# Kernel tuning notes

Measured on AMD Instinct MI355X. Metric: run time of the kernel, lower is better.

The kernel has to match this reference:

```python
"""Two layers of a hybrid decoder trunk with parallel gated token mixers.

Each layer (sandwich RMSNorm around both sub-layers):
  h   = RMSNorm_pre(x)
  z   = h @ W_in            one combined projection; columns split into
                            [gMLP u|v | diff-attn q|k|v | pool channels | 3 branch gates]
  yA  = chunked causal gMLP spatial gating   (4 groups x 128 ch, chunk 128)
  yB  = causal differential attention, NoPE  (4 heads, q/k 2x64, v 128)
  yC  = causal multi-scale pooling mixer     (4 groups x 128 ch, windows 2/4/8/16)
  m   = sum_i sigmoid(gate_i) * (y_i @ W_branch_i)   (each D_MODEL wide)
  x   = x + RMSNorm_post(m @ W_out)
  x   = x + RMSNorm_post(SwiGLU(RMSNorm_pre(x)))
Input x: (BATCH, SEQ, D_MODEL) float32. Output: (BATCH, SEQ, D_MODEL).
"""
import math
import jax, jax.numpy as jnp
from jax import lax
import numpy as np

D_MODEL = 1024
BATCH = 8
SEQ = 2048
DEPTH = 2

CHUNK = 128
A_GROUPS = 4
A_GROUP_DIM = 128
A_WIDTH = A_GROUPS * A_GROUP_DIM
B_HEADS = 4
B_HEAD_DIM = 64
B_VDIM = 2 * B_HEAD_DIM
B_WIDTH = B_HEADS * B_VDIM
Q_BLOCK = 128
C_WINDOWS = (2, 4, 8, 16)
C_GROUPS = len(C_WINDOWS)
C_GROUP_DIM = 128
C_WIDTH = C_GROUPS * C_GROUP_DIM
N_BRANCH = 3
BRANCH_WIDTH = 512
IN_A = 2 * A_WIDTH
IN_Q = B_HEADS * 2 * B_HEAD_DIM
IN_K = B_HEADS * 2 * B_HEAD_DIM
IN_V = B_WIDTH
IN_C = C_WIDTH
IN_G = N_BRANCH * D_MODEL
IN_TOTAL = IN_A + IN_Q + IN_K + IN_V + IN_C + IN_G
SPLITS = tuple(int(s) for s in np.cumsum([IN_A, IN_Q, IN_K, IN_V, IN_C]))
D_FF = -(-8 * D_MODEL // (3 * 256)) * 256
EPS = 1e-6


def rmsnorm(x, g):
    xf = x.astype(jnp.float32)
    y = xf * lax.rsqrt(jnp.mean(xf * xf, axis=-1, keepdims=True) + EPS)
    return (y * g.astype(jnp.float32)).astype(x.dtype)


def layernorm(x, g, b):
    xf = x.astype(jnp.float32)
    mu = jnp.mean(xf, axis=-1, keepdims=True)
    var = jnp.mean(jnp.square(xf - mu), axis=-1, keepdims=True)
    y = (xf - mu) * lax.rsqrt(var + EPS)
    return (y * g.astype(jnp.float32) + b.astype(jnp.float32)).astype(x.dtype)


def lambda_init_fn(layer_idx):
    return 0.8 - 0.6 * math.exp(-0.3 * layer_idx)


def gmlp_branch(za, vn_g, vn_b, w_s, b_s):
    bsz, s, _ = za.shape
    u, v = jnp.split(za, 2, axis=-1)
    v = layernorm(v, vn_g, vn_b)
    vc = v.reshape(bsz, s // CHUNK, CHUNK, A_GROUPS, A_GROUP_DIM)
    causal = jnp.tril(jnp.ones((CHUNK, CHUNK), dtype=bool))
    ws = jnp.where(causal[None], w_s, jnp.zeros_like(w_s))
    mixed = jnp.einsum('gts,bcsgd->bctgd', ws, vc) + b_s.T[None, None, :, :, None]
    return u * mixed.reshape(bsz, s, A_WIDTH)


def diff_attention(q, k, v, lq1, lk1, lq2, lk2, subln_g, lambda_init):
    bsz, s, _ = q.shape
    q = q.reshape(bsz, s, B_HEADS, 2, B_HEAD_DIM)
    k = k.reshape(bsz, s, B_HEADS, 2, B_HEAD_DIM)
    v = v.reshape(bsz, s, B_HEADS, B_VDIM)
    f32 = jnp.float32
    lam = (jnp.exp(jnp.sum(lq1.astype(f32) * lk1.astype(f32)))
           - jnp.exp(jnp.sum(lq2.astype(f32) * lk2.astype(f32))) + lambda_init)
    scale = B_HEAD_DIM ** -0.5
    nb = s // Q_BLOCK
    qb = jnp.moveaxis(q.reshape(bsz, nb, Q_BLOCK, B_HEADS, 2, B_HEAD_DIM), 1, 0)
    kpos = jnp.arange(s)

    def block(args):
        qblk, i = args
        sc = jnp.einsum('bqhcd,bkhcd->bhcqk', qblk, k).astype(f32) * scale
        qpos = i * Q_BLOCK + jnp.arange(Q_BLOCK)
        mask = kpos[None, :] <= qpos[:, None]
        sc = jnp.where(mask, sc, -jnp.inf)
        p = jax.nn.softmax(sc, axis=-1)
        w = p[:, :, 0] - lam * p[:, :, 1]
        return jnp.einsum('bhqk,bkhe->bqhe', w.astype(v.dtype), v)

    out = lax.map(block, (qb, jnp.arange(nb)))
    out = jnp.moveaxis(out, 0, 1).reshape(bsz, s, B_HEADS, B_VDIM)
    out = rmsnorm(out, subln_g) * (1.0 - lambda_init)
    return out.reshape(bsz, s, B_WIDTH)


def pool_branch(p, w_pool, pool_scale):
    bsz, s, _ = p.shape
    pf = p.astype(jnp.float32)
    csum = jnp.concatenate([jnp.zeros((bsz, 1, C_WIDTH), jnp.float32),
                            lax.cumsum(pf, axis=1)], axis=1)
    t = jnp.arange(s)
    outs = []
    for g, w in enumerate(C_WINDOWS):
        sl = slice(g * C_GROUP_DIM, (g + 1) * C_GROUP_DIM)
        c = csum[..., sl]
        lo = jnp.take(c, jnp.maximum(t + 1 - w, 0), axis=1)
        cnt = jnp.minimum(t + 1, w).astype(jnp.float32)
        outs.append((c[:, 1:] - lo) / cnt[None, :, None] - pf[..., sl])
    pooled = jnp.stack(outs, axis=2).astype(p.dtype)
    y = jnp.einsum('bsgc,gcd->bsgd', pooled, w_pool).reshape(bsz, s, C_WIDTH)
    return y * pool_scale


def setup_inputs(seed: int = 0) -> dict:
    key = jax.random.key(seed)
    ks = jax.random.split(key, 24)
    f32 = jnp.float32
    nrm = lambda k, shape, scale: jax.random.normal(k, shape, f32) * scale
    gain = lambda k, shape: 1.0 + 0.05 * jax.random.normal(k, shape, f32)
    L = DEPTH
    return {
        "x": jax.random.normal(ks[0], (BATCH, SEQ, D_MODEL), f32),
        "norm_mix_pre": gain(ks[1], (L, D_MODEL)),
        "w_in": nrm(ks[2], (L, D_MODEL, IN_TOTAL), D_MODEL ** -0.5),
        "gmlp_norm_g": gain(ks[3], (L, A_WIDTH)),
        "gmlp_norm_b": nrm(ks[4], (L, A_WIDTH), 0.02),
        "gmlp_w_s": nrm(ks[5], (L, A_GROUPS, CHUNK, CHUNK), CHUNK ** -0.5),
        "gmlp_b_s": gain(ks[6], (L, A_GROUPS, CHUNK)),
        "lambda_q1": nrm(ks[7], (L, B_HEAD_DIM), 0.1),
        "lambda_k1": nrm(ks[8], (L, B_HEAD_DIM), 0.1),
        "lambda_q2": nrm(ks[9], (L, B_HEAD_DIM), 0.1),
        "lambda_k2": nrm(ks[10], (L, B_HEAD_DIM), 0.1),
        "diff_subln_g": gain(ks[11], (L, B_VDIM)),
        "pool_w": nrm(ks[12], (L, C_GROUPS, C_GROUP_DIM, C_GROUP_DIM), C_GROUP_DIM ** -0.5),
        "pool_scale": gain(ks[13], (L, C_WIDTH)),
        "w_branch": nrm(ks[14], (L, N_BRANCH, BRANCH_WIDTH, D_MODEL), BRANCH_WIDTH ** -0.5),
        "w_out": nrm(ks[15], (L, D_MODEL, D_MODEL), D_MODEL ** -0.5),
        "norm_mix_post": gain(ks[16], (L, D_MODEL)),
        "norm_ffn_pre": gain(ks[17], (L, D_MODEL)),
        "w_ffn_in": nrm(ks[18], (L, D_MODEL, 2 * D_FF), D_MODEL ** -0.5),
        "w_ffn_out": nrm(ks[19], (L, D_FF, D_MODEL), D_FF ** -0.5),
        "norm_ffn_post": gain(ks[20], (L, D_MODEL)),
    }


def reference(x, norm_mix_pre, w_in, gmlp_norm_g, gmlp_norm_b, gmlp_w_s, gmlp_b_s,
              lambda_q1, lambda_k1, lambda_q2, lambda_k2, diff_subln_g, pool_w,
              pool_scale, w_branch, w_out, norm_mix_post, norm_ffn_pre, w_ffn_in,
              w_ffn_out, norm_ffn_post):
    bsz, s, _ = x.shape
    for l in range(DEPTH):
        h = rmsnorm(x, norm_mix_pre[l])
        z = h @ w_in[l]
        za, zq, zk, zv, zc, zg = jnp.split(z, SPLITS, axis=-1)
        ya = gmlp_branch(jax.nn.gelu(za, approximate=False), gmlp_norm_g[l],
                         gmlp_norm_b[l], gmlp_w_s[l], gmlp_b_s[l])
        yb = diff_attention(zq, zk, zv, lambda_q1[l], lambda_k1[l], lambda_q2[l],
                            lambda_k2[l], diff_subln_g[l], lambda_init_fn(l))
        yc = pool_branch(zc, pool_w[l], pool_scale[l])
        ys = jnp.stack([ya, yb, yc], axis=2)
        up = jnp.einsum('bsnw,nwd->bsnd', ys, w_branch[l])
        gates = jax.nn.sigmoid(zg).reshape(bsz, s, N_BRANCH, D_MODEL)
        merged = jnp.sum(gates * up, axis=2)
        x = x + rmsnorm(merged @ w_out[l], norm_mix_post[l])
        h = rmsnorm(x, norm_ffn_pre[l])
        g, u = jnp.split(h @ w_ffn_in[l], 2, axis=-1)
        f = (jax.nn.silu(g) * u) @ w_ffn_out[l]
        x = x + rmsnorm(f, norm_ffn_post[l])
    return x
```

## Files before the change

kernel.hip:

```cpp
#include <hip/hip_runtime.h>
#include <hip/hip_cooperative_groups.h>
#include <cstdio>
#include <cstdint>
#include <cmath>
namespace cg = cooperative_groups;

typedef unsigned short bf16_t;
typedef short bf16x8 __attribute__((ext_vector_type(8)));
typedef float f32x4 __attribute__((ext_vector_type(4)));
typedef float f32x2 __attribute__((ext_vector_type(2)));
typedef unsigned u32x4 __attribute__((ext_vector_type(4)));
typedef unsigned u32x2 __attribute__((ext_vector_type(2)));
typedef int v4i_t __attribute__((ext_vector_type(4)));
typedef int v8i_t __attribute__((ext_vector_type(8)));

constexpr int NB = 8, SEQ = 2048, DM = 1024, MTOK = NB * SEQ;
constexpr int IN_TOTAL = 6144, DFF = 2816;
constexpr int NWAVES = 8, NTHR = 512;
constexpr float EPS = 1e-6f;
constexpr float C2 = 0.125f * 1.4426950408889634f;
constexpr int LDS_BYTES = 147456;

constexpr size_t MiB = 1u << 20;
constexpr size_t WS_W = 0;
// ... 38 lines not shown
    return v < 0.f ? m : v - m;
}
__device__ __forceinline__ float sigmoid1(float v) { return __builtin_amdgcn_rcpf(1.0f + __builtin_amdgcn_exp2f(v * -1.4426950408889634f)); }

struct Unit { int pm, pn, n; const bf16_t* A; const bf16_t* B; };
struct Gemm { int lda; int K; };
__host__ __device__ __forceinline__ int perm32(int rho) { const int n = rho >> 4, i = rho & 15; return 8 * (i >> 2) + 4 * n + (i & 3); }

constexpr int NXCD = 8, WGM = 4;
struct StaticOrder {
    int nM, nN, nwg, G, c; const bf16_t* A; const bf16_t* Bt; size_t atile, btile;
    __device__ void init(int M, int N, int G_, int c_, const bf16_t* A_, int lda, const bf16_t* Bt_, int K) { nM = M / 256; nN = N / 256; nwg = nM * nN; G = G_; c = c_; A = A_; Bt = Bt_; atile = (size_t)256 * lda; btile = (size_t)256 * K; }
    __device__ bool tile(int i, int& pm, int& pn) const {
        const long L = (long)i * G + c; if (L >= nwg) return false;
        int wgid = (int)L; { const int q = nwg / NXCD, r = nwg % NXCD, xcd = wgid % NXCD, off = wgid / NXCD; wgid = (xcd < r ? xcd * (q + 1) : r * (q + 1) + (xcd - r) * q) + off; }
        const int nig = WGM * nN, gid = wgid / nig, fm = gid * WGM, gsz = (nM - fm) < WGM ? (nM - fm) : WGM;
        pm = fm + ((wgid % nig) % gsz); pn = (wgid % nig) / gsz; return true;
    }
    __device__ bool next(int i, Unit& u) const { if (!tile(i, u.pm, u.pn)) return false; u.n = 0; u.A = A + u.pm * atile; u.B = Bt + u.pn * btile; return true; }
};
struct BranchOrder {
    StaticOrder so; const bf16_t* A0; const bf16_t* Bt; size_t bstride;
    __device__ bool next(int i, Unit& u) const {
        const int ti = i / 3, n = i - 3 * ti;
        if (!so.tile(ti, u.pm, u.pn)) return false;
        u.n = n; const size_t aoff = (size_t)(n > 0 ? 1 : 0) * ((WS_H - WS_ZA) / 2) + (size_t)(n > 1 ? 1 : 0) * 512;
        u.A = A0 + aoff + u.pm * so.atile; u.B = Bt + (size_t)n * bstride + u.pn * so.btile; return true;
    }
};

struct EpiIn {
    static constexpr bool PERM = true, AFTER_DRAIN = false, CHAIN = false, FP8 = false;
    bf16_t *ZA, *QKV, *ZC;
    __device__ __forceinline__ void operator()(const f32x4 (&acc)[2][2][4][2], const Unit& u, int wr, int wc, int fr, int fq) const {
        const int pn = u.pn; const int row0 = u.pm * 256 + wr * 64 + fr;
        bf16_t* base; int ldc, colt; bool act = false; float sc = 1.f;
        if (pn < 4) { base = ZA; ldc = 1024; colt = pn * 256; act = true; }
        else if (pn < 10) { base = QKV; ldc = 1536; colt = (pn - 4) * 256; if (pn < 6) sc = C2; }
        else { base = ZC; ldc = 512; colt = (pn - 10) * 256; }
        const int col0 = colt + wc * 32 + 8 * fq;
#pragma unroll
        for (int ai = 0; ai < 2; ++ai)
#pragma unroll
            for (int m = 0; m < 4; ++m) { bf16_t* rowp = base + (size_t)(row0 + ai * 128 + m * 16) * ldc + col0;
#pragma unroll
                for (int bj = 0; bj < 2; ++bj) { f32x4 v0 = acc[ai][bj][m][0], v1 = acc[ai][bj][m][1];
                    if (act) {
#pragma unroll
                        for (int e = 0; e < 4; ++e) { v0[e] = gelu1(v0[e]); v1[e] = gelu1(v1[e]); }
                    }
                    v0 = v0 * sc; v1 = v1 * sc;
                    u32x4 w; w.x = pk2(v0[0], v0[1]); w.y = pk2(v0[2], v0[3]); w.z = pk2(v1[0], v1[1]); w.w = pk2(v1[2], v1[3]);
                    *(u32x4*)(rowp + bj * 128) = w; } }
    }
};
struct EpiGate {
    static constexpr bool PERM = true, AFTER_DRAIN = false, CHAIN = false, FP8 = true;
    unsigned char* G8;
    __device__ __forceinline__ void operator()(const f32x4 (&acc)[2][2][4][2], const Unit& u, int wr, int wc, int fr, int fq) const {
        const int row0 = u.pm * 256 + wr * 64 + fr, col0 = u.pn * 256 + wc * 32 + 8 * fq;
#pragma unroll
        for (int ai = 0; ai < 2; ++ai)
#pragma unroll
            for (int m = 0; m < 4; ++m) { unsigned char* rowp = G8 + (size_t)(row0 + ai * 128 + m * 16) * 3072 + col0;
#pragma unroll
                for (int bj = 0; bj < 2; ++bj) { unsigned q[8];
#pragma unroll
                    for (int e = 0; e < 4; ++e) { q[e] = (unsigned)fminf(sigmoid1(acc[ai][bj][m][0][e] * (1.0f / WG8_SCALE)) * 256.0f, 255.0f); q[4 + e] = (unsigned)fminf(sigmoid1(acc[ai][bj][m][1][e] * (1.0f / WG8_SCALE)) * 256.0f, 255.0f); }
                    u32x2 w; w.x = q[0] | (q[1] << 8) | (q[2] << 16) | (q[3] << 24); w.y = q[4] | (q[5] << 8) | (q[6] << 16) | (q[7] << 24);
                    *(u32x2*)(rowp + bj * 128) = w; } }
    }
};
__device__ __forceinline__ void gate8(const u32x2 w, f32x4& g0, f32x4& g1) {
    g0 = (f32x4){(float)(w.x & 0xffu), (float)((w.x >> 8) & 0xffu), (float)((w.x >> 16) & 0xffu), (float)(w.x >> 24)};
    g1 = (f32x4){(float)(w.y & 0xffu), (float)((w.y >> 8) & 0xffu), (float)((w.y >> 16) & 0xffu), (float)(w.y >> 24)};
    g0 = g0 * (1.0f / 256.0f) + (0.5f / 256.0f); g1 = g1 * (1.0f / 256.0f) + (0.5f / 256.0f);
}
struct EpiBranch {
    static constexpr bool PERM = true, AFTER_DRAIN = false, CHAIN = true, FP8 = false;
    const unsigned char* G8; bf16_t* MG;
    __device__ __forceinline__ void operator()(f32x4 (&acc)[2][2][4][2], const Unit& u, int wr, int wc, int fr, int fq) const {
        const int n = u.n; const int row0 = u.pm * 256 + wr * 64 + fr, col0 = u.pn * 256 + wc * 32 + 8 * fq;
#pragma unroll
        for (int ai = 0; ai < 2; ++ai)
#pragma unroll
            for (int m = 0; m < 4; ++m) { const size_t row = (size_t)(row0 + ai * 128 + m * 16);
#pragma unroll
                for (int bj = 0; bj < 2; ++bj) { const int col = col0 + bj * 128;
                    const unsigned char* gp = G8 + row * 3072 + n * 1024 + col;
                    f32x4 g0, g1; gate8(*(const u32x2*)gp, g0, g1);
                    if (n < 2) { f32x4 h0, h1; gate8(*(const u32x2*)(gp + 1024), h0, h1);
#pragma unroll
                        for (int e = 0; e < 4; ++e) { g0[e] *= __builtin_amdgcn_rcpf(h0[e]); g1[e] *= __builtin_amdgcn_rcpf(h1[e]); }
                        acc[ai][bj][m][0] *= g0; acc[ai][bj][m][1] *= g1;
                    } else { const f32x4 v0 = acc[ai][bj][m][0] * g0, v1 = acc[ai][bj][m][1] * g1;
                        u32x4 w; w.x = pk2(v0[0], v0[1]); w.y = pk2(v0[2], v0[3]); w.z = pk2(v1[0], v1[1]); w.w = pk2(v1[2], v1[3]); *(u32x4*)(MG + row * 1024 + col) = w; } } }
    }
};
struct EpiF32 {
    static constexpr bool PERM = true, AFTER_DRAIN = false, CHAIN = false, FP8 = false;
    float* O;
    __device__ __forceinline__ void operator()(const f32x4 (&acc)[2][2][4][2], const Unit& u, int wr, int wc, int fr, int fq) const {
        const int row0 = u.pm * 256 + wr * 64 + fr, col0 = u.pn * 256 + wc * 32 + 8 * fq;
#pragma unroll
        for (int ai = 0; ai < 2; ++ai)
#pragma unroll
            for (int m = 0; m < 4; ++m) { float* rowp = O + (size_t)(row0 + ai * 128 + m * 16) * 1024 + col0;
#pragma unroll
                for (int bj = 0; bj < 2; ++bj) { *(f32x4*)(rowp + bj * 128) = acc[ai][bj][m][0]; *(f32x4*)(rowp + bj * 128 + 4) = acc[ai][bj][m][1]; } }
    }
};
struct EpiSwiglu {
    static constexpr bool PERM = true, AFTER_DRAIN = false, CHAIN = false, FP8 = false;
    bf16_t* F;
    __device__ __forceinline__ void operator()(const f32x4 (&acc)[2][2][4][2], const Unit& u, int wr, int wc, int fr, int fq) const {
        const int row0 = u.pm * 256 + wr * 64 + fr, col0 = u.pn * 128 + wc * 32 + 8 * fq;
#pragma unroll
        for (int ai = 0; ai < 2; ++ai)
#pragma unroll
            for (int m = 0; m < 4; ++m) { bf16_t* rowp = F + (size_t)(row0 + ai * 128 + m * 16) * DFF + col0;
                f32x4 v0, v1;
#pragma unroll
                for (int e = 0; e < 4; ++e) { const float g0 = acc[ai][0][m][0][e], g1 = acc[ai][0][m][1][e];
                    v0[e] = g0 * sigmoid1(g0) * acc[ai][1][m][0][e]; v1[e] = g1 * sigmoid1(g1) * acc[ai][1][m][1][e]; }
                u32x4 w; w.x = pk2(v0[0], v0[1]); w.y = pk2(v0[2], v0[3]); w.z = pk2(v1[0], v1[1]); w.w = pk2(v1[2], v1[3]);
                *(u32x4*)rowp = w; }
    }
};

#define EX_LAS __attribute__((address_space(3)))
struct PanelRms {
    unsigned long long* xbuf;
    __device__ __forceinline__ void run(const f32x4 (&v)[2][2][4][2], const Unit& u, int wr, int wc, int fr, int fq, EX_LAS unsigned char* lds, int wid, int lane) const {
        EX_LAS float* P = (EX_LAS float*)lds;
        EX_LAS float* S = (EX_LAS float*)(lds + 4096);
#pragma unroll
        for (int ai = 0; ai < 2; ++ai)
#pragma unroll
            for (int m = 0; m < 4; ++m) {
                float q = 0.f;
#pragma unroll
                for (int bj = 0; bj < 2; ++bj)
#pragma unroll
                    for (int n = 0; n < 2; ++n) { const f32x4 x = v[ai][bj][m][n]; q += (x[0] * x[0] + x[1] * x[1]) + (x[2] * x[2] + x[3] * x[3]); }
                q += __shfl_xor(q, 16); q += __shfl_xor(q, 32);
                if (fq == 0) P[(ai * 128 + wr * 64 + m * 16 + fr) * 4 + wc] = q;
            }
        asm volatile("s_waitcnt lgkmcnt(0)" ::: "memory"); __builtin_amdgcn_s_barrier(); asm volatile("" ::: "memory");
        const int row = wid * 32 + (lane & 31);
        if (lane < 32) {
            const float tot = (P[row * 4 + 0] + P[row * 4 + 1]) + (P[row * 4 + 2] + P[row * 4 + 3]);
            unsigned long long* slot = xbuf + (size_t)(u.pm * 256 + row) * 4;
            __hip_atomic_store(slot + u.pn, (1ull << 32) | (unsigned long long)__float_as_uint(tot), __ATOMIC_RELAXED, __HIP_MEMORY_SCOPE_AGENT);
            float ss = 0.f;
#pragma unroll
            for (int t = 0; t < 4; ++t) { unsigned long long w = 0ull;
#pragma unroll 1
                for (unsigned it = 0; it < (1u << 20); ++it) { w = __hip_atomic_load(slot + t, __ATOMIC_RELAXED, __HIP_MEMORY_SCOPE_AGENT); if ((w >> 32) != 0ull) break; __builtin_amdgcn_s_sleep(1); }
                ss += __uint_as_float((unsigned)w); }
            S[row] = 1.0f / sqrtf(ss * (1.0f / 1024.0f) + EPS);
        }
        asm volatile("s_waitcnt vmcnt(0) lgkmcnt(0)" ::: "memory"); __builtin_amdgcn_s_barrier(); asm volatile("" ::: "memory");
    }
};
template <bool BASE_BF>
struct EpiRmsRes {
    static constexpr bool PERM = true, AFTER_DRAIN = true, CHAIN = false, FP8 = false;
    const void* base; float* out_f32; bf16_t* out_bf; const float* gpost; const float* gnext; bf16_t* xn; unsigned char* xn8; PanelRms st1, st2; unsigned* wait_word; unsigned wait_val;
    __device__ __forceinline__ void operator()(const f32x4 (&)[2][2][4][2], const Unit&, int, int, int, int) const {}
    __device__ __forceinline__ void fused(f32x4 (&acc)[2][2][4][2], const Unit& u, int wr, int wc, int fr, int fq, EX_LAS unsigned char* lds, int wid, int lane) const {
        const EX_LAS float* S = (const EX_LAS float*)(lds + 4096);
        const int col0 = u.pn * 256 + wc * 32 + 8 * fq;
        if (wait_word && wid == 0) {
#pragma unroll 1
            for (unsigned it = 0; it < (1u << 21); ++it) { if ((unsigned)__builtin_amdgcn_readfirstlane(__hip_atomic_load(wait_word, __ATOMIC_RELAXED, __HIP_MEMORY_SCOPE_AGENT)) >= wait_val) break; __builtin_amdgcn_s_sleep(2); }
        }
        u32x4 preb[2][4][2]; f32x4 pref[4][2][2];
        if constexpr (BASE_BF) {
#pragma unroll
            for (int ai = 0; ai < 2; ++ai)
#pragma unroll
                for (int m = 0; m < 4; ++m) { const size_t off = (size_t)(u.pm * 256 + ai * 128 + wr * 64 + m * 16 + fr) * 1024 + col0;
#pragma unroll
                    for (int bj = 0; bj < 2; ++bj) preb[ai][m][bj] = *(const u32x4*)((const bf16_t*)base + off + bj * 128); }
        } else {
#pragma unroll
            for (int m = 0; m < 4; ++m) { const size_t off = (size_t)(u.pm * 256 + wr * 64 + m * 16 + fr) * 1024 + col0;
#pragma unroll
                for (int bj = 0; bj < 2; ++bj)
#pragma unroll
                    for (int n = 0; n < 2; ++n) pref[m][bj][n] = *(const f32x4*)((const float*)base + off + bj * 128 + n * 4); }
        }
        st1.run(acc, u, wr, wc, fr, fq, lds, wid, lane);
#pragma unroll
        for (int ai = 0; ai < 2; ++ai)
#pragma unroll
            for (int m = 0; m < 4; ++m) { const int r = ai * 128 + wr * 64 + m * 16 + fr; const float sr = S[r]; const size_t off = (size_t)(u.pm * 256 + r) * 1024 + col0;
#pragma unroll
                for (int bj = 0; bj < 2; ++bj) {
                    f32x4 b0, b1;
                    if constexpr (BASE_BF) { const u32x4 w = preb[ai][m][bj]; b0 = (f32x4){bflo(w.x), bfhi(w.x), bflo(w.y), bfhi(w.y)}; b1 = (f32x4){bflo(w.z), bfhi(w.z), bflo(w.w), bfhi(w.w)}; }
                    else { b0 = (ai == 0) ? pref[m][bj][0] : *(const f32x4*)((const float*)base + off + bj * 128); b1 = (ai == 0) ? pref[m][bj][1] : *(const f32x4*)((const float*)base + off + bj * 128 + 4); }
                    const f32x4 g0 = *(const f32x4*)(gpost + col0 + bj * 128), g1 = *(const f32x4*)(gpost + col0 + bj * 128 + 4);
                    acc[ai][bj][m][0] = b0 + acc[ai][bj][m][0] * sr * g0; acc[ai][bj][m][1] = b1 + acc[ai][bj][m][1] * sr * g1; }
                asm volatile("" : "+v"(acc[ai][0][m][0]), "+v"(acc[ai][0][m][1]), "+v"(acc[ai][1][m][0]), "+v"(acc[ai][1][m][1]));
                if (m & 1) asm volatile("" ::: "memory"); }
        if (gnext) st2.run(acc, u, wr, wc, fr, fq, lds, wid, lane);
#pragma unroll
        for (int ai = 0; ai < 2; ++ai)
#pragma unroll
            for (int m = 0; m < 4; ++m) { const int r = ai * 128 + wr * 64 + m * 16 + fr; const float sr = S[r]; const size_t off = (size_t)(u.pm * 256 + r) * 1024 + col0;
#pragma unroll
                for (int bj = 0; bj < 2; ++bj) { const f32x4 x0 = acc[ai][bj][m][0], x1 = acc[ai][bj][m][1];
                    if (out_f32) { *(f32x4*)(out_f32 + off + bj * 128) = x0; *(f32x4*)(out_f32 + off + bj * 128 + 4) = x1; }
                    else { u32x4 w; w.x = pk2(x0[0], x0[1]); w.y = pk2(x0[2], x0[3]); w.z = pk2(x1[0], x1[1]); w.w = pk2(x1[2], x1[3]); *(u32x4*)(out_bf + off + bj * 128) = w; }
                    if (gnext) { const f32x4 g0 = *(const f32x4*)(gnext + col0 + bj * 128), g1 = *(const f32x4*)(gnext + col0 + bj * 128 + 4);
                        const f32x4 h0 = x0 * sr * g0, h1 = x1 * sr * g1;
                        u32x4 w; w.x = pk2(h0[0], h0[1]); w.y = pk2(h0[2], h0[3]); w.z = pk2(h1[0], h1[1]); w.w = pk2(h1[2], h1[3]);
                        *(u32x4*)(xn + off + bj * 128) = w;
                        if (xn8) { u32x2 w8; w8.x = pk4_fp8(h0[0], h0[1], h0[2], h0[3]); w8.y = pk4_fp8(h1[0], h1[1], h1[2], h1[3]); *(u32x2*)(xn8 + off + bj * 128) = w8; } } }
                asm volatile("" ::: "memory"); }
    }
};

#define PG8_LAS __attribute__((address_space(3)))
constexpr int BK = 64, HALF = 128, HTB = HALF * BK * 2, STAGE_BYTES = 8 * HTB;
__host__ __device__ __forceinline__ int lds_byte(int r, int c) { const int st = (r >> 4) * 2 + (c >> 5), rr = r & 15, cc = c & 31, ob = rr * 64 + cc * 2; return st * 1024 + (ob ^ (((ob >> 9) & 1) << 5)); }
__host__ __device__ __forceinline__ void stage_rc(int b, int& R, int& C) { const int st = b / 1024, sb = b % 1024, swz = sb ^ (((sb >> 9) & 1) << 5); R = (st >> 1) * 16 + swz / 64; C = (st & 1) * 32 + (swz % 64) / 2; }

template <class Epi, class Sched>
__device__ __forceinline__ void gemm_phase(PG8_LAS unsigned char* lds, const Gemm g, const Sched& S, const Epi& E, int wave_) {
    const int tid_ = fresh_tid(wave_);
    const int tid = tid_, wid = __builtin_amdgcn_readfirstlane(tid >> 6), lane = tid & 63, wr = wid >> 2, wc = wid & 3, fr = lane & 15, fq = lane >> 4;
    const int K = g.K, nt = K / BK;
    unsigned voffA[2], voffB[2];
#pragma unroll
    for (int i = 0; i < 2; ++i) { int R, C; stage_rc(tid * 16 + i * 8192, R, C); const int Rb = Epi::PERM ? ((R & ~31) + perm32(R & 31)) : R;
        voffA[i] = (unsigned)(R * g.lda + C) * 2u; voffB[i] = (unsigned)(Rb * K + C) * 2u; }
    const size_t kstep = (size_t)(BK * 2);
    const size_t hstepA = (size_t)HALF * g.lda * 2, hstepB = (size_t)HALF * K * 2;
    const unsigned ldsw = (unsigned)wid * 1024u;
    const int aoff = lds_byte(wr * 64 + fr, fq * 8), boff = lds_byte(wc * 32 + fr, fq * 8);
#define PG8_SA(b, h) (((b) * 2 + (h)) * HTB)
#define PG8_SB(b, h) ((4 + (b) * 2 + (h)) * HTB)
#define PG8_STAGE(bufoff, gbase, voff) do { _Pragma("unroll") for (int _i = 0; _i < 2; ++_i) \
        __builtin_amdgcn_global_load_lds((const unsigned*)((const char*)(gbase) + (voff)[_i]), (PG8_LAS unsigned*)(lds + (bufoff) + ldsw + _i * 8192), 16, 0, 0); } while (0)
    PG8_LAS unsigned char* const fa = lds + aoff; PG8_LAS unsigned char* fb_ = lds + 4 * HTB + boff; asm volatile("" : "+v"(fb_)); PG8_LAS unsigned char* const fb = fb_;
#define PG8_FA(b, h) (((b) * 2 + (h)) * HTB)
#define PG8_FB(b, h) (((b) * 2 + (h)) * HTB)
#define PG8_LDA(dst, b, h) do { if constexpr (Epi::FP8) { _Pragma("unroll") for (int m = 0; m < 4; ++m) dst##8[m] = __builtin_shufflevector(*(const PG8_LAS v4i_t*)(fa + PG8_FA(b, h) + m * 2048), *(const PG8_LAS v4i_t*)(fa + PG8_FA(b, h) + m * 2048 + 1024), 0, 1, 2, 3, 4, 5, 6, 7); } \
        else { _Pragma("unroll") for (int m = 0; m < 4; ++m) _Pragma("unroll") for (int k = 0; k < 2; ++k) dst[m][k] = *(const PG8_LAS bf16x8*)(fa + PG8_FA(b, h) + m * 2048 + k * 1024); } } while (0)
#define PG8_LDB(dst, b, h) do { if constexpr (Epi::FP8) { _Pragma("unroll") for (int n = 0; n < 2; ++n) dst##8[n] = __builtin_shufflevector(*(const PG8_LAS v4i_t*)(fb + PG8_FB(b, h) + n * 2048), *(const PG8_LAS v4i_t*)(fb + PG8_FB(b, h) + n * 2048 + 1024), 0, 1, 2, 3, 4, 5, 6, 7); } \
        else { _Pragma("unroll") for (int n = 0; n < 2; ++n) _Pragma("unroll") for (int k = 0; k < 2; ++k) dst[n][k] = *(const PG8_LAS bf16x8*)(fb + PG8_FB(b, h) + n * 2048 + k * 1024); } } while (0)
#define PG8_MMA(ai, bj, At, Bt) do { __builtin_amdgcn_s_setprio(1); \
        if constexpr (Epi::FP8) { _Pragma("unroll") for (int m = 0; m < 4; ++m) _Pragma("unroll") for (int n = 0; n < 2; ++n) \
            asm volatile("v_mfma_f32_16x16x128_f8f6f4 %0, %1, %2, %0" : "+v"(acc[ai][bj][m][n]) : "v"(Bt##8[n]), "v"(At##8[m])); }   \
        else { _Pragma("unroll") for (int m = 0; m < 4; ++m) _Pragma("unroll") for (int n = 0; n < 2; ++n) _Pragma("unroll") for (int k = 0; k < 2; ++k) \
            acc[ai][bj][m][n] = __builtin_amdgcn_mfma_f32_16x16x32_bf16(Bt[n][k], At[m][k], acc[ai][bj][m][n], 0, 0, 0); } \
        __builtin_amdgcn_s_setprio(0); } while (0)
// ... 558 lines not shown
    const float rs=out_scale/sqrtf(tot*(1.f/128.f)+EPS);
    u32x4 o;o.x=pk2(x[i][0]*rs*g0[0],x[i][1]*rs*g0[1]);o.y=pk2(x[i][2]*rs*g0[2],x[i][3]*rs*g0[3]);o.z=pk2(x[i][4]*rs*g1[0],x[i][5]*rs*g1[1]);o.w=pk2(x[i][6]*rs*g1[2],x[i][7]*rs*g1[3]);
    *(u32x4*)(YB+(rowb+row)*1024+h*128+vh*64+ch*8)=o;}
  asm volatile("s_waitcnt lgkmcnt(0)":::"memory");
}
constexpr int ATTN_LDS_BYTES=LDS_BYTES;
#undef SBAR
#undef WAIT_BAR
}

#define LAS __attribute__((address_space(3)))
constexpr size_t WS_CTL = 242 * MiB, CTL_ZERO_BYTES = 32768;
constexpr int LDSCTL_OFF = 131072, MISC_OFF = LDSCTL_OFF + 320;
#define XB_TMO      128
#define XB_XCNT(j)  (256  + 64 * (j))
#define XB_XSUB(j)  (1280 + 64 * (j))
#define XB_XGEN(j)  (2304 + 64 * (j))
#define XB_TOP      3328
#define XB_TOPGEN   3392
#define XCD_BAR_WORDS 3456
#define XB_SPIN_CAP (1u << 18)

__device__ __forceinline__ unsigned xb_ld(unsigned* p)              { return __hip_atomic_load(p, __ATOMIC_RELAXED, __HIP_MEMORY_SCOPE_AGENT); }
__device__ __forceinline__ unsigned xb_add(unsigned* p, unsigned v) { return __hip_atomic_fetch_add(p, v, __ATOMIC_RELAXED, __HIP_MEMORY_SCOPE_AGENT); }
__device__ __forceinline__ unsigned xb_xcc_id() { return (unsigned)__builtin_amdgcn_s_getreg((3 << 11) | 20) & 0xFu; }
#define XB_SPIN(cond, bar) do { unsigned _sp = 0; while (cond) { __builtin_amdgcn_s_sleep(1); \
    if ((++_sp & 255u) == 0u) { if (xb_ld(&(bar)[XB_TMO])) break; if (_sp > XB_SPIN_CAP) { atomicAdd(&(bar)[XB_TMO], 1u); break; } } } } while (0)

struct XcdBarrier {
    unsigned* bar; unsigned x;
    volatile LAS unsigned* st;
};

__device__ __forceinline__ XcdBarrier xcd_barrier_post(unsigned* bar, volatile LAS unsigned* st) {
    XcdBarrier b; b.bar = bar; b.x = xb_xcc_id(); b.st = st;
    if (threadIdx.x == 0) { st[3] = xb_add(&bar[XB_XCNT(b.x)], 1u); st[2] = blockIdx.x; }
    return b;
}
__device__ __forceinline__ void xcd_barrier_complete(unsigned* bar, unsigned x, unsigned& nloc, unsigned& nx) {
    const unsigned G = gridDim.x * gridDim.y * gridDim.z;
    unsigned sum, cnt, mine, sp = 0u;
    for (;;) {
        sum = 0u; cnt = 0u; mine = 0u;
#pragma unroll
        for (unsigned j = 0; j < 16; ++j) { const unsigned c = xb_ld(&bar[XB_XCNT(j)]); sum += c; cnt += (c > 0u) ? 1u : 0u; mine = (j == x) ? c : mine; }
        if (sum == G) break;
        __builtin_amdgcn_s_sleep(1);
        if ((++sp & 255u) == 0u) { if (xb_ld(&bar[XB_TMO])) break; if (sp > XB_SPIN_CAP) { atomicAdd(&bar[XB_TMO], 1u); break; } }
    }
    nloc = mine > 0u ? mine : 1u; nx = cnt > 0u ? cnt : 1u;
}

__device__ __forceinline__ void xcd_barrier(const XcdBarrier& b, bool thread0) {
    asm volatile("s_waitcnt vmcnt(0)" ::: "memory");
    __syncthreads();
    if (thread0) {
        unsigned* bar = b.bar;
        __builtin_amdgcn_s_waitcnt(0);
        unsigned nloc = b.st[0], nx = b.st[1];
        if (nloc == 0u) { xcd_barrier_complete(bar, b.x, nloc, nx); b.st[0] = nloc; b.st[1] = nx; }
        const unsigned old = xb_add(&bar[XB_XSUB(b.x)], 1u);
        const unsigned gen = old / nloc;
        if (old + 1u == (gen + 1u) * nloc) {
            __builtin_amdgcn_fence(__ATOMIC_RELEASE, "agent");
            asm volatile("s_waitcnt vmcnt(0)" ::: "memory");
            const unsigned og = xb_add(&bar[XB_TOP], 1u);
            const unsigned tg = og / nx;
            if (og + 1u == (tg + 1u) * nx) xb_add(&bar[XB_TOPGEN], 1u);
            else XB_SPIN(xb_ld(&bar[XB_TOPGEN]) == tg, bar);
            __builtin_amdgcn_fence(__ATOMIC_ACQUIRE, "agent");
            xb_add(&bar[XB_XGEN(b.x)], 1u);
            asm volatile("s_waitcnt vmcnt(0)" ::: "memory");
        } else {
            XB_SPIN(xb_ld(&bar[XB_XGEN(b.x)]) == gen, bar);
            __builtin_amdgcn_fence(__ATOMIC_ACQUIRE, "agent");
            asm volatile("s_waitcnt vmcnt(0)" ::: "memory");
        }
    }
    __syncthreads();
}

#define XB_XSUB2(j) (4096 + 64 * (j))
#define XB_XGEN2(j) (4608 + 64 * (j))
#define XB_TOP5 5248
#define XB_TOP6 5312
#define XB_TOP4 5184
#define XB_TOP3 5120
__device__ __forceinline__ void xcc_barrier(unsigned* bar, unsigned x, bool thread0, bool arrive_top, unsigned wait_top, int top_word) {
    asm volatile("s_waitcnt vmcnt(0)" ::: "memory");
    __syncthreads();
    if (thread0) {
        __builtin_amdgcn_s_waitcnt(0);
        const unsigned old = xb_add(&bar[XB_XSUB2(x)], 1u);
        const unsigned gen = old / 32u;
        if (old + 1u == (gen + 1u) * 32u) {
            __builtin_amdgcn_fence(__ATOMIC_RELEASE, "agent");
            asm volatile("s_waitcnt vmcnt(0)" ::: "memory");
            if (arrive_top) xb_add(&bar[top_word], 1u);
            if (wait_top != 0u) XB_SPIN(xb_ld(&bar[top_word]) < wait_top, bar);
            __builtin_amdgcn_fence(__ATOMIC_ACQUIRE, "agent");
            xb_add(&bar[XB_XGEN2(x)], 1u);
            asm volatile("s_waitcnt vmcnt(0)" ::: "memory");
        } else {
            XB_SPIN(xb_ld(&bar[XB_XGEN2(x)]) == gen, bar);
            __builtin_amdgcn_fence(__ATOMIC_ACQUIRE, "agent");
            asm volatile("s_waitcnt vmcnt(0)" ::: "memory");
        }
    }
    __syncthreads();
}

struct Args { const float* in[21]; float* out; unsigned char* ws; };
#define GRID_SYNC() do { XcdBarrier bar_; bar_.bar = (unsigned*)(ws + WS_CTL); bar_.x = xb_xcc_id(); bar_.st = (volatile LAS unsigned*)((LAS unsigned char*)lds + MISC_OFF) + 8; xcd_barrier(bar_, fresh_tid(my_wave) == 0); } while (0)
#define LOCAL_SYNC_EX(arrive_, wait_) LOCAL_SYNC_EX2(arrive_, wait_, XB_TOP3)
#define LOCAL_SYNC_EX2(arrive_, wait_, topw_) do { unsigned z_ = 0u; asm volatile("" : "+v"(z_)); LAS unsigned* fa_ = (LAS unsigned*)((LAS unsigned char*)lds + MISC_OFF + z_) + 12; \
        if (__builtin_amdgcn_readfirstlane(*(volatile LAS unsigned*)fa_) != 0u) xcc_barrier((unsigned*)(ws + WS_CTL), xb_xcc_id(), fresh_tid(my_wave) == 0, (arrive_), (wait_), (topw_)); else GRID_SYNC(); } while (0)
#define LOCAL_SYNC() LOCAL_SYNC_EX(false, 0u)

__global__ void __launch_bounds__(NTHR, 2) fwd_megakernel(Args args) {
    extern __shared__ __attribute__((aligned(16))) unsigned char lds[];
    cg::grid_group grid = cg::this_grid();
    const int my_wave = __builtin_amdgcn_readfirstlane(threadIdx.x >> 6);
    Ctx C;
    typedef const __attribute__((address_space(4))) unsigned long long* kargp_t;
    kargp_t kp;
#define FRESH_CTX() do { const int t_ = fresh_tid(my_wave); C.lds = lds; C.tid = t_; C.lane = t_ & 63; C.wave = __builtin_amdgcn_readfirstlane(t_ >> 6); \
        C.gw = blockIdx.x * NWAVES + C.wave; C.ngw = gridDim.x * NWAVES; kp = (kargp_t)__builtin_amdgcn_kernarg_segment_ptr(); asm volatile("" : "+s"(kp)); G = gridDim.x; { unsigned z_ = 0u; asm volatile("" : "+v"(z_)); LAS unsigned* ra_ = (LAS unsigned*)((LAS unsigned char*)lds + MISC_OFF + z_) + 10; bid = (int)__builtin_amdgcn_readfirstlane(*(volatile LAS unsigned*)ra_); } asm volatile("" : "+s"(G), "+s"(bid)); } while (0)
#define GASP __attribute__((address_space(1)))
#define IN(k) ((const float*)(const GASP float*)kp[k])
#define xout ((float*)(GASP float*)kp[21])
#define ws ((unsigned char*)(GASP unsigned char*)kp[22])
#define x_in IN(0)
#define ZA ((bf16_t*)(ws + WS_ZA))
#define QKV ((bf16_t*)(ws + WS_QKV))
#define ZC ((bf16_t*)(ws + WS_ZC))
#define GB ((bf16_t*)(ws + WS_G))
#define G8B ((unsigned char*)(ws + WS_G))
#define H8B ((G == 256) ? (unsigned char*)xout + 32 * MiB : (unsigned char*)(ws + WS_MG))
#define MGB ((bf16_t*)(ws + WS_MG))
#define HB ((bf16_t*)(ws + WS_H))
#define PB ((float*)(ws + WS_P))
    int G, bid;
    FRESH_CTX();
    for (int u = C.tid; u < (LDS_BYTES - LDSCTL_OFF) / 4; u += NTHR) ((LAS unsigned*)((LAS unsigned char*)lds + LDSCTL_OFF))[u] = 0u;
    __syncthreads();
    (void)xcd_barrier_post((unsigned*)(ws + WS_CTL), (volatile LAS unsigned*)((LAS unsigned char*)lds + MISC_OFF) + 8);
    __syncthreads();
    FRESH_CTX();
    if (G == 0x7fffffff) grid.sync();

    convert_mixer_weights(C, IN(2), IN(14), IN(15), IN(12), ws);
    for (int m = C.gw; m < MTOK; m += 4 * C.ngw) rms_rows4_to_bf16(x_in, IN(1), HB, H8B, m, C.ngw, C.lane);
    { u32x4* z = (u32x4*)(ws + WS_XH); const int nz = (int)((2 * MiB) / 16);
      for (int i = (bid * NTHR + C.tid); i < nz; i += G * NTHR) z[i] = (u32x4){0u, 0u, 0u, 0u};
      u32x4* z2 = (u32x4*)(ws + WS_XS); const int nz2 = (int)((8 * XS_BANK) / 16);
      for (int i = (bid * NTHR + C.tid); i < nz2; i += G * NTHR) z2[i] = (u32x4){0u, 0u, 0u, 0u}; }
    GRID_SYNC();
    if (fresh_tid(my_wave) == 0) {
        volatile LAS unsigned* misc = (volatile LAS unsigned*)((LAS unsigned char*)lds + MISC_OFF);
        unsigned* barw = (unsigned*)(ws + WS_CTL); bool ok = (gridDim.x == 256);
#pragma unroll
        for (int j = 0; j < 8; ++j) ok = ok && (xb_ld(&barw[XB_XCNT(j)]) == 32u);
        const unsigned xme = xb_xcc_id();
        if (ok && xme < 8u) { misc[10] = misc[11] * 8u + xme; misc[12] = 1u; }
    }
    __syncthreads();

#pragma unroll 1
    for (int l = 0; l < 2; ++l) {

        FRESH_CTX();
        { Gemm g{1024, 1024}; StaticOrder S; S.init(MTOK, 3072, G, bid, HB, 1024, (const bf16_t*)(ws + WS_WIN), 1024);
          EpiIn E{ZA, QKV, ZC};
          GEMM_PHASE(EpiIn, StaticOrder, g, S, E); }
        FRESH_CTX();
        { Gemm g{512, 512}; StaticOrder S; S.init(MTOK, 3072, G, bid, (const bf16_t*)H8B, 512, (const bf16_t*)(ws + WS_WG8), 512);
          EpiGate E{G8B};
          GEMM_PHASE(EpiGate, StaticOrder, g, S, E); }
        LOCAL_SYNC_EX2(true, 0u, XB_TOP5);
        FRESH_CTX();
        { const float linit = 0.8f - 0.6f * expf(-0.3f * (float)l);
          const float d1 = wave_sum(IN(7)[l * 64 + C.lane] * IN(8)[l * 64 + C.lane]), d2 = wave_sum(IN(9)[l * 64 + C.lane] * IN(10)[l * 64 + C.lane]);
          const float lam = expf(d1) - expf(d2) + linit;
          const int vcu = (G % 8 == 0) ? (bid % 8) * (G / 8) + bid / 8 : bid;
#define MIX_LIGHT(u_) do { const int uu_ = (u_); if (uu_ & 1) pool_unit(C, uu_ >> 1, ZC, (const bf16_t*)(ws + WS_WPOOL), IN(13) + l * 512, HB); \
              else gmlp_unit(C, uu_ >> 1, ZA, IN(3) + l * 512, IN(4) + l * 512, IN(5) + (size_t)l * 4 * 128 * 128, IN(6) + l * 512); } while (0)
          int njobs, jgrp, jq0, jq1, jvlo, jvhi, jstep, side_pos = -1;
          if (G == 256) {
              const int sx = vcu & 7, kx = sx & 3;
              side_pos = 1 + ((vcu >> 3) & 1);
              njobs = 2; jgrp = vcu >> 3; jq0 = 7 - kx; jq1 = kx; jvlo = jvhi = sx >> 2; jstep = 0;
          } else {
#pragma unroll 1
              for (int u = bid; u < 1024; u += G) MIX_LIGHT(u);
              njobs = (256 - bid + G - 1) / G; jgrp = 0; jq0 = 0; jq1 = 0; jvlo = 0; jvhi = 1; jstep = G;
          }
#define MIX_SIDE() do { { unsigned z_ = 0u; asm volatile("" : "+v"(z_)); LAS unsigned* fa_ = (LAS unsigned*)((LAS unsigned char*)lds + MISC_OFF + z_) + 12; \
              if (__builtin_amdgcn_readfirstlane(*(volatile LAS unsigned*)fa_) != 0u && fresh_tid(my_wave) == 0) { unsigned* barw_ = (unsigned*)(ws + WS_CTL); XB_SPIN(xb_ld(&barw_[XB_TOP5]) < 8u * (unsigned)(l + 1), barw_); } } \
              __syncthreads(); FRESH_CTX(); \
              convert_ffn_weights(C, IN(18) + (size_t)l * 1024 * 2 * DFF, IN(19) + (size_t)l * DFF * 1024, ws); __syncthreads(); \
              _Pragma("unroll 1") for (int jl_ = 0; jl_ < 4; ++jl_) MIX_LIGHT(((G % 8 == 0) ? (bid % 8) * (G / 8) + bid / 8 : bid) * 4 + jl_); } while (0)
#pragma unroll 1
          for (int j = 0; j <= njobs; ++j) {
              if (j == side_pos) MIX_SIDE();
              if (j == njobs) break;
              int grp_, qb_;
              if (jstep == 0) { grp_ = jgrp; qb_ = (j == 0) ? jq0 : jq1; } else { const int a = bid + j * jstep; grp_ = a >> 3; qb_ = a & 7; }
              const int b_ = grp_ >> 2, h_ = grp_ & 3;
#pragma unroll 1
              for (int p_ = 2 * jvlo; p_ < 2 * jvhi + 2; ++p_) { const int c_ = p_ & 1, vh_ = p_ >> 1;
                  attn_body::attn_unit<8>(b_, qb_, QKV + h_ * 128 + c_ * 64, QKV + 512 + h_ * 128 + c_ * 64, QKV + 1024 + h_ * 128 + vh_ * 64, c_, vh_, lam, (char*)lds, my_wave); }
              if (jvlo == jvhi) attn_body::attn_finish_half(b_, h_, qb_, jvlo, HB, IN(11) + l * 128, 1.0f - linit, (unsigned long long*)(ws + WS_XH) + ((size_t)(l * 32 + grp_) * 8 + qb_) * 512, (char*)lds, my_wave);
              else attn_body::attn_finish(b_, h_, qb_, HB, IN(11) + l * 128, 1.0f - linit, (char*)lds, my_wave);
          }
#undef MIX_SIDE
#undef MIX_LIGHT
        }
        LOCAL_SYNC_EX(true, 0u);
        FRESH_CTX();
        if (G != 256) convert_ffn_weights(C, IN(18) + (size_t)l * 1024 * 2 * DFF, IN(19) + (size_t)l * DFF * 1024, ws);
        __syncthreads();
        FRESH_CTX();
        { Gemm g{1024, 512}; BranchOrder S; S.so.init(MTOK, 1024, G, bid, nullptr, 1024, nullptr, 512);
          S.A0 = ZA; S.Bt = (const bf16_t*)(ws + WS_WB); S.bstride = (size_t)1024 * 512;
          EpiBranch E{G8B, MGB};
          GEMM_PHASE(EpiBranch, BranchOrder, g, S, E); }
        LOCAL_SYNC();
        if (G == 256) {
            FRESH_CTX();
            { Gemm g{1024, 1024}; StaticOrder S; S.init(MTOK, 1024, G, bid, MGB, 1024, (const bf16_t*)(ws + WS_WOUT), 1024);
              const PanelRms p1{(unsigned long long*)(ws + WS_XS + (size_t)(4 * l + 0) * XS_BANK)}, p2{(unsigned long long*)(ws + WS_XS + (size_t)(4 * l + 1) * XS_BANK)};
              if (l == 0) { EpiRmsRes<false> E{x_in, nullptr, ZA, IN(16) + l * DM, IN(17) + l * DM, HB, nullptr, p1, p2, nullptr, 0u}; GEMM_PHASE(EpiRmsRes<false>, StaticOrder, g, S, E); }
              else { EpiRmsRes<true> E{(const bf16_t*)xout, nullptr, ZA, IN(16) + l * DM, IN(17) + l * DM, HB, nullptr, p1, p2, nullptr, 0u}; GEMM_PHASE(EpiRmsRes<true>, StaticOrder, g, S, E); } }
            LOCAL_SYNC_EX(false, 8u * (unsigned)(l + 1));
        } else {
            FRESH_CTX();
            { Gemm g{1024, 1024}; StaticOrder S; S.init(MTOK, 1024, G, bid, MGB, 1024, (const bf16_t*)(ws + WS_WOUT), 1024);
              EpiF32 E{PB};
              GEMM_PHASE(EpiF32, StaticOrder, g, S, E); }
            GRID_SYNC();
            FRESH_CTX();
            for (int m = C.gw; m < MTOK; m += C.ngw)
                res_norm_row(PB + (size_t)m * DM, ((l == 0) ? x_in : (const float*)xout) + (size_t)m * DM, xout + (size_t)m * DM, IN(16) + l * DM, IN(17) + l * DM, HB + (size_t)m * DM, nullptr, C.lane);
            GRID_SYNC();
        }
        FRESH_CTX();
        { Gemm g{1024, 1024}; StaticOrder S; S.init(MTOK, 2 * DFF, G, bid, HB, 1024, (const bf16_t*)(ws + WS_WF1), 1024);
          EpiSwiglu E{GB};
          GEMM_PHASE(EpiSwiglu, StaticOrder, g, S, E); }
        if (l == 0) LOCAL_SYNC_EX2(true, 0u, XB_TOP4); else LOCAL_SYNC_EX2(true, 0u, XB_TOP6);
        FRESH_CTX();
        bool lm7; { unsigned z_ = 0u; asm volatile("" : "+v"(z_)); LAS unsigned* fa_ = (LAS unsigned*)((LAS unsigned char*)lds + MISC_OFF + z_) + 12; lm7 = __builtin_amdgcn_readfirstlane(*(volatile LAS unsigned*)fa_) != 0u; }
        if (l == 0 && !lm7) convert_mixer_weights(C, IN(2) + (size_t)1024 * IN_TOTAL, IN(14) + (size_t)3 * 512 * 1024, IN(15) + (size_t)1024 * 1024, IN(12) + (size_t)4 * 128 * 128, ws);
        __syncthreads();
        if (G == 256) {
            FRESH_CTX();
            { Gemm g{DFF, DFF}; StaticOrder S; S.init(MTOK, 1024, G, bid, GB, DFF, (const bf16_t*)(ws + WS_WF2), DFF);
              const PanelRms p1{(unsigned long long*)(ws + WS_XS + (size_t)(4 * l + 2) * XS_BANK)}, p2{(unsigned long long*)(ws + WS_XS + (size_t)(4 * l + 3) * XS_BANK)};
              bool lm9; { unsigned z_ = 0u; asm volatile("" : "+v"(z_)); LAS unsigned* fa_ = (LAS unsigned*)((LAS unsigned char*)lds + MISC_OFF + z_) + 12; lm9 = __builtin_amdgcn_readfirstlane(*(volatile LAS unsigned*)fa_) != 0u; }
              EpiRmsRes<true> E{ZA, (l == 0) ? nullptr : xout, (bf16_t*)xout, IN(20) + l * DM, (l == 0) ? IN(1) + DM : nullptr, HB, H8B, p1, p2, (l == 1 && lm9) ? (unsigned*)(ws + WS_CTL) + XB_TOP6 : nullptr, 8u};
              GEMM_PHASE(EpiRmsRes<true>, StaticOrder, g, S, E); }
        } else {
            FRESH_CTX();
            { Gemm g{DFF, DFF}; StaticOrder S; S.init(MTOK, 1024, G, bid, GB, DFF, (const bf16_t*)(ws + WS_WF2), DFF);
              EpiF32 E{PB};
              GEMM_PHASE(EpiF32, StaticOrder, g, S, E); }
            GRID_SYNC();
            FRESH_CTX();
            for (int m = C.gw; m < MTOK; m += C.ngw)
                res_norm_row(PB + (size_t)m * DM, xout + (size_t)m * DM, xout + (size_t)m * DM, IN(20) + l * DM, (l == 0) ? IN(1) + DM : nullptr, HB + (size_t)m * DM, H8B + (size_t)m * DM, C.lane);
        }
        if (l == 0) {
            FRESH_CTX();
            bool lm8; { unsigned z_ = 0u; asm volatile("" : "+v"(z_)); LAS unsigned* fa_ = (LAS unsigned*)((LAS unsigned char*)lds + MISC_OFF + z_) + 12; lm8 = __builtin_amdgcn_readfirstlane(*(volatile LAS unsigned*)fa_) != 0u; }
            if (lm8) {
                if (C.tid == 0) { unsigned* barw = (unsigned*)(ws + WS_CTL); XB_SPIN(xb_ld(&barw[XB_TOP4]) < 8u, barw); }
                __syncthreads();
                convert_mixer_weights(C, IN(2) + (size_t)1024 * IN_TOTAL, IN(14) + (size_t)3 * 512 * 1024, IN(15) + (size_t)1024 * 1024, IN(12) + (size_t)4 * 128 * 128, ws);
            }
            GRID_SYNC();
        }
    }
}

#undef IN
#undef xout
#undef ws
#undef x_in
#undef ZA
#undef QKV
#undef ZC
#undef GB
#undef G8B
#undef H8B
#undef MGB
#undef HB
#undef PB
extern "C" void kernel_launch(void* const* d_in, const int* in_sizes, int n_in, void* d_out, int out_size, void* d_ws, size_t ws_size, hipStream_t stream) {
    static int grid = 0;
    if (grid == 0) {
        if (n_in != 21 || out_size != MTOK * DM || ws_size < WS_END) { fprintf(stderr, "kernel_launch: unexpected problem (n_in %d out %d ws %zu)\n", n_in, out_size, ws_size); grid = -1; return; }
        int dev = 0, cus = 0, per_cu = 0;
        hipGetDevice(&dev); hipDeviceGetAttribute(&cus, hipDeviceAttributeMultiprocessorCount, dev);
        hipFuncSetAttribute((const void*)fwd_megakernel, hipFuncAttributeMaxDynamicSharedMemorySize, LDS_BYTES);
        hipOccupancyMaxActiveBlocksPerMultiprocessor(&per_cu, (const void*)fwd_megakernel, NTHR, LDS_BYTES);
        if (per_cu < 1) { fprintf(stderr, "kernel_launch: occupancy query says %d\n", per_cu); per_cu = 1; }
        (void)hipGetLastError();
        grid = cus * 1;
    }
    if (grid < 0) return;
    if (hipMemsetAsync((char*)d_ws + WS_CTL, 0, CTL_ZERO_BYTES, stream) != hipSuccess) { fprintf(stderr, "kernel_launch: memset of the barrier words failed\n"); return; }
    Args a{};
    for (int i = 0; i < 21; ++i) a.in[i] = (const float*)d_in[i];
    a.out = (float*)d_out; a.ws = (unsigned char*)d_ws;
    void* kargs[] = {&a};
    hipError_t e = hipLaunchCooperativeKernel((const void*)fwd_megakernel, dim3(grid), dim3(NTHR), kargs, LDS_BYTES, stream);
    if (e != hipSuccess) fprintf(stderr, "cooperative launch failed: %s (grid %d)\n", hipGetErrorString(e), grid);
}
```

Measured before the change: 1.352 ms.

## Hoist gate loads in branch epilogue and replace local top-syncs with grid syncs

```diff
diff --git a/kernel.hip b/kernel.hip
--- a/kernel.hip
+++ b/kernel.hip
@@ -144,19 +144,26 @@
     __device__ __forceinline__ void operator()(f32x4 (&acc)[2][2][4][2], const Unit& u, int wr, int wc, int fr, int fq) const {
         const int n = u.n; const int row0 = u.pm * 256 + wr * 64 + fr, col0 = u.pn * 256 + wc * 32 + 8 * fq;
 #pragma unroll
-        for (int ai = 0; ai < 2; ++ai)
+        for (int ai = 0; ai < 2; ++ai) {
+            u32x2 gw[4][2], hw[4][2];
+#pragma unroll
+            for (int m = 0; m < 4; ++m)
+#pragma unroll
+                for (int bj = 0; bj < 2; ++bj) { const unsigned char* gp = G8 + (size_t)(row0 + ai * 128 + m * 16) * 3072 + n * 1024 + col0 + bj * 128;
+                    gw[m][bj] = *(const u32x2*)gp; hw[m][bj] = (n < 2) ? *(const u32x2*)(gp + 1024) : (u32x2){0u, 0u}; }
 #pragma unroll
             for (int m = 0; m < 4; ++m) { const size_t row = (size_t)(row0 + ai * 128 + m * 16);
 #pragma unroll
                 for (int bj = 0; bj < 2; ++bj) { const int col = col0 + bj * 128;
-                    const unsigned char* gp = G8 + row * 3072 + n * 1024 + col;
-                    f32x4 g0, g1; gate8(*(const u32x2*)gp, g0, g1);
-                    if (n < 2) { f32x4 h0, h1; gate8(*(const u32x2*)(gp + 1024), h0, h1);
+                    f32x4 g0, g1; gate8(gw[m][bj], g0, g1);
+                    if (n < 2) { f32x4 h0, h1; gate8(hw[m][bj], h0, h1);
 #pragma unroll
                         for (int e = 0; e < 4; ++e) { g0[e] *= __builtin_amdgcn_rcpf(h0[e]); g1[e] *= __builtin_amdgcn_rcpf(h1[e]); }
                         acc[ai][bj][m][0] *= g0; acc[ai][bj][m][1] *= g1;
                     } else { const f32x4 v0 = acc[ai][bj][m][0] * g0, v1 = acc[ai][bj][m][1] * g1;
                         u32x4 w; w.x = pk2(v0[0], v0[1]); w.y = pk2(v0[2], v0[3]); w.z = pk2(v1[0], v1[1]); w.w = pk2(v1[2], v1[3]); *(u32x4*)(MG + row * 1024 + col) = w; } } }
+            asm volatile("" ::: "memory");
+        }
     }
 };
 struct EpiF32 {
@@ -228,15 +235,11 @@
 template <bool BASE_BF>
 struct EpiRmsRes {
     static constexpr bool PERM = true, AFTER_DRAIN = true, CHAIN = false, FP8 = false;
-    const void* base; float* out_f32; bf16_t* out_bf; const float* gpost; const float* gnext; bf16_t* xn; unsigned char* xn8; PanelRms st1, st2; unsigned* wait_word; unsigned wait_val;
+    const void* base; float* out_f32; bf16_t* out_bf; const float* gpost; const float* gnext; bf16_t* xn; unsigned char* xn8; PanelRms st1, st2;
     __device__ __forceinline__ void operator()(const f32x4 (&)[2][2][4][2], const Unit&, int, int, int, int) const {}
     __device__ __forceinline__ void fused(f32x4 (&acc)[2][2][4][2], const Unit& u, int wr, int wc, int fr, int fq, EX_LAS unsigned char* lds, int wid, int lane) const {
         const EX_LAS float* S = (const EX_LAS float*)(lds + 4096);
         const int col0 = u.pn * 256 + wc * 32 + 8 * fq;
-        if (wait_word && wid == 0) {
-#pragma unroll 1
-            for (unsigned it = 0; it < (1u << 21); ++it) { if ((unsigned)__builtin_amdgcn_readfirstlane(__hip_atomic_load(wait_word, __ATOMIC_RELAXED, __HIP_MEMORY_SCOPE_AGENT)) >= wait_val) break; __builtin_amdgcn_s_sleep(2); }
-        }
         u32x4 preb[2][4][2]; f32x4 pref[4][2][2];
         if constexpr (BASE_BF) {
 #pragma unroll
@@ -961,8 +964,6 @@
 
 #define XB_XSUB2(j) (4096 + 64 * (j))
 #define XB_XGEN2(j) (4608 + 64 * (j))
-#define XB_TOP5 5248
-#define XB_TOP6 5312
 #define XB_TOP4 5184
 #define XB_TOP3 5120
 __device__ __forceinline__ void xcc_barrier(unsigned* bar, unsigned x, bool thread0, bool arrive_top, unsigned wait_top, int top_word) {
@@ -1056,7 +1057,7 @@
         { Gemm g{512, 512}; StaticOrder S; S.init(MTOK, 3072, G, bid, (const bf16_t*)H8B, 512, (const bf16_t*)(ws + WS_WG8), 512);
           EpiGate E{G8B};
           GEMM_PHASE(EpiGate, StaticOrder, g, S, E); }
-        LOCAL_SYNC_EX2(true, 0u, XB_TOP5);
+        GRID_SYNC();
         FRESH_CTX();
         { const float linit = 0.8f - 0.6f * expf(-0.3f * (float)l);
           const float d1 = wave_sum(IN(7)[l * 64 + C.lane] * IN(8)[l * 64 + C.lane]), d2 = wave_sum(IN(9)[l * 64 + C.lane] * IN(10)[l * 64 + C.lane]);
@@ -1067,16 +1068,14 @@
           int njobs, jgrp, jq0, jq1, jvlo, jvhi, jstep, side_pos = -1;
           if (G == 256) {
               const int sx = vcu & 7, kx = sx & 3;
-              side_pos = 1 + ((vcu >> 3) & 1);
+              side_pos = (vcu >> 3) % 3;
               njobs = 2; jgrp = vcu >> 3; jq0 = 7 - kx; jq1 = kx; jvlo = jvhi = sx >> 2; jstep = 0;
           } else {
 #pragma unroll 1
               for (int u = bid; u < 1024; u += G) MIX_LIGHT(u);
               njobs = (256 - bid + G - 1) / G; jgrp = 0; jq0 = 0; jq1 = 0; jvlo = 0; jvhi = 1; jstep = G;
           }
-#define MIX_SIDE() do { { unsigned z_ = 0u; asm volatile("" : "+v"(z_)); LAS unsigned* fa_ = (LAS unsigned*)((LAS unsigned char*)lds + MISC_OFF + z_) + 12; \
-              if (__builtin_amdgcn_readfirstlane(*(volatile LAS unsigned*)fa_) != 0u && fresh_tid(my_wave) == 0) { unsigned* barw_ = (unsigned*)(ws + WS_CTL); XB_SPIN(xb_ld(&barw_[XB_TOP5]) < 8u * (unsigned)(l + 1), barw_); } } \
-              __syncthreads(); FRESH_CTX(); \
+#define MIX_SIDE() do { __syncthreads(); FRESH_CTX(); \
               convert_ffn_weights(C, IN(18) + (size_t)l * 1024 * 2 * DFF, IN(19) + (size_t)l * DFF * 1024, ws); __syncthreads(); \
               _Pragma("unroll 1") for (int jl_ = 0; jl_ < 4; ++jl_) MIX_LIGHT(((G % 8 == 0) ? (bid % 8) * (G / 8) + bid / 8 : bid) * 4 + jl_); } while (0)
 #pragma unroll 1
@@ -1109,8 +1108,8 @@
             FRESH_CTX();
             { Gemm g{1024, 1024}; StaticOrder S; S.init(MTOK, 1024, G, bid, MGB, 1024, (const bf16_t*)(ws + WS_WOUT), 1024);
               const PanelRms p1{(unsigned long long*)(ws + WS_XS + (size_t)(4 * l + 0) * XS_BANK)}, p2{(unsigned long long*)(ws + WS_XS + (size_t)(4 * l + 1) * XS_BANK)};
-              if (l == 0) { EpiRmsRes<false> E{x_in, nullptr, ZA, IN(16) + l * DM, IN(17) + l * DM, HB, nullptr, p1, p2, nullptr, 0u}; GEMM_PHASE(EpiRmsRes<false>, StaticOrder, g, S, E); }
-              else { EpiRmsRes<true> E{(const bf16_t*)xout, nullptr, ZA, IN(16) + l * DM, IN(17) + l * DM, HB, nullptr, p1, p2, nullptr, 0u}; GEMM_PHASE(EpiRmsRes<true>, StaticOrder, g, S, E); } }
+              if (l == 0) { EpiRmsRes<false> E{x_in, nullptr, ZA, IN(16) + l * DM, IN(17) + l * DM, HB, nullptr, p1, p2}; GEMM_PHASE(EpiRmsRes<false>, StaticOrder, g, S, E); }
+              else { EpiRmsRes<true> E{(const bf16_t*)xout, nullptr, ZA, IN(16) + l * DM, IN(17) + l * DM, HB, nullptr, p1, p2}; GEMM_PHASE(EpiRmsRes<true>, StaticOrder, g, S, E); } }
             LOCAL_SYNC_EX(false, 8u * (unsigned)(l + 1));
         } else {
             FRESH_CTX();
@@ -1127,7 +1126,7 @@
         { Gemm g{1024, 1024}; StaticOrder S; S.init(MTOK, 2 * DFF, G, bid, HB, 1024, (const bf16_t*)(ws + WS_WF1), 1024);
           EpiSwiglu E{GB};
           GEMM_PHASE(EpiSwiglu, StaticOrder, g, S, E); }
-        if (l == 0) LOCAL_SYNC_EX2(true, 0u, XB_TOP4); else LOCAL_SYNC_EX2(true, 0u, XB_TOP6);
+        if (l == 0) LOCAL_SYNC_EX2(true, 0u, XB_TOP4); else GRID_SYNC();
         FRESH_CTX();
         bool lm7; { unsigned z_ = 0u; asm volatile("" : "+v"(z_)); LAS unsigned* fa_ = (LAS unsigned*)((LAS unsigned char*)lds + MISC_OFF + z_) + 12; lm7 = __builtin_amdgcn_readfirstlane(*(volatile LAS unsigned*)fa_) != 0u; }
         if (l == 0 && !lm7) convert_mixer_weights(C, IN(2) + (size_t)1024 * IN_TOTAL, IN(14) + (size_t)3 * 512 * 1024, IN(15) + (size_t)1024 * 1024, IN(12) + (size_t)4 * 128 * 128, ws);
@@ -1136,8 +1135,7 @@
             FRESH_CTX();
             { Gemm g{DFF, DFF}; StaticOrder S; S.init(MTOK, 1024, G, bid, GB, DFF, (const bf16_t*)(ws + WS_WF2), DFF);
               const PanelRms p1{(unsigned long long*)(ws + WS_XS + (size_t)(4 * l + 2) * XS_BANK)}, p2{(unsigned long long*)(ws + WS_XS + (size_t)(4 * l + 3) * XS_BANK)};
-              bool lm9; { unsigned z_ = 0u; asm volatile("" : "+v"(z_)); LAS unsigned* fa_ = (LAS unsigned*)((LAS unsigned char*)lds + MISC_OFF + z_) + 12; lm9 = __builtin_amdgcn_readfirstlane(*(volatile LAS unsigned*)fa_) != 0u; }
-              EpiRmsRes<true> E{ZA, (l == 0) ? nullptr : xout, (bf16_t*)xout, IN(20) + l * DM, (l == 0) ? IN(1) + DM : nullptr, HB, H8B, p1, p2, (l == 1 && lm9) ? (unsigned*)(ws + WS_CTL) + XB_TOP6 : nullptr, 8u};
+              EpiRmsRes<true> E{ZA, (l == 0) ? nullptr : xout, (bf16_t*)xout, IN(20) + l * DM, (l == 0) ? IN(1) + DM : nullptr, HB, H8B, p1, p2};
               GEMM_PHASE(EpiRmsRes<true>, StaticOrder, g, S, E); }
         } else {
             FRESH_CTX();
```

Measured after the change: 1.331 ms. Within noise of the previous version (-1.5%).
